# Performance work log

Measured on AMD Instinct MI355X. Metric: run time of the kernel, lower is better.

Reference implementation:

```python
import math
import jax
import jax.numpy as jnp
from jax import lax
import numpy as np

D_MODEL = 2048
BATCH = 16
SEQ = 256
DEPTH = 4
DEC_BATCH = 8
DEC_SEQ = 1024
PAST_LEN = 256

GRID_W = 64
N_MIXERS = 3
N_A = (DEPTH + 2) // 3
N_B = (DEPTH + 1) // 3
N_C = DEPTH // 3
NORM_EPS = 1e-6

MLA_HEADS = 16
QK_NOPE = 128
QK_ROPE = 64
V_HEAD = 128
KV_LORA = 512
MLA_WIDTH = MLA_HEADS * V_HEAD
MLA_NQ = MLA_HEADS * (QK_NOPE + QK_ROPE)
MLA_IN = MLA_NQ + KV_LORA + QK_ROPE + MLA_WIDTH
ROPE_BASE = 10000.0
Q_BLOCK = 128

S5_WIDTH = D_MODEL
S5_GROUP = 16
S5_GROUPS = S5_WIDTH // S5_GROUP
S5_STATE = 64
DT_MIN = 1e-3
DT_MAX = 1e-1

GLA_HEADS = 4
GLA_DK = D_MODEL // 2 // GLA_HEADS
GLA_DV = D_MODEL // GLA_HEADS
GATE_RANK = 16
GATE_NORM = 16.0
GLA_CHUNK = 64
GLA_NK = GLA_HEADS * GLA_DK
GLA_NV = GLA_HEADS * GLA_DV
GLA_IN = 2 * GLA_NK + 2 * GLA_NV + 2 * GATE_RANK


def rms_norm(x, g):
    xf = x.astype(jnp.float32)
    y = xf * lax.rsqrt(jnp.mean(xf * xf, axis=-1, keepdims=True) + NORM_EPS)
    return (y * g.astype(jnp.float32)).astype(x.dtype)


def ada_modulation(cond, w, b):
    m = jax.nn.silu(cond) @ w + b
    shift, scale, gate = jnp.split(m[:, None, :], 3, axis=-1)
    return shift, scale, gate


def axial_rope_angles(n_tok):
    rows = n_tok // GRID_W
    row = jnp.repeat(jnp.arange(rows), GRID_W).astype(jnp.float32)
    col = jnp.tile(jnp.arange(GRID_W), rows).astype(jnp.float32)
    half = QK_ROPE // 2
    inv_freq = 1.0 / (ROPE_BASE ** (jnp.arange(0, half, 2, dtype=jnp.float32) / half))
    return row[:, None] * inv_freq, col[:, None] * inv_freq


def rotate_half_pairs(x, ang):
    x1, x2 = jnp.split(x, 2, axis=-1)
    cos = jnp.cos(ang)[:, None, :].astype(x.dtype)
    sin = jnp.sin(ang)[:, None, :].astype(x.dtype)
    return jnp.concatenate([x1 * cos - x2 * sin, x1 * sin + x2 * cos], axis=-1)


def apply_axial_rope(x, ang_row, ang_col):
    xr, xc = jnp.split(x, 2, axis=-1)
    return jnp.concatenate([rotate_half_pairs(xr, ang_row), rotate_half_pairs(xc, ang_col)], axis=-1)


def blocked_attention(q, k, v):
    b, s, h, dq = q.shape
    nb = s // Q_BLOCK
    scale = dq ** -0.5
    qb = q.reshape(b, nb, Q_BLOCK, h, dq).transpose(1, 0, 2, 3, 4)

    def one_block(qi):
        sc = jnp.einsum('bqhd,bkhd->bhqk', qi, k).astype(jnp.float32) * scale
        p = jax.nn.softmax(sc, axis=-1).astype(v.dtype)
        return jnp.einsum('bhqk,bkhd->bqhd', p, v)

    o = lax.map(one_block, qb)
    return o.transpose(1, 0, 2, 3, 4).reshape(b, s, h, v.shape[-1])


def mla_project(h, w_in, kv_norm):
    b, t, _ = h.shape
    q, ckv, krope, gate = jnp.split(h @ w_in, [MLA_NQ, MLA_NQ + KV_LORA, MLA_NQ + KV_LORA + QK_ROPE], axis=-1)
    q = q.reshape(b, t, MLA_HEADS, QK_NOPE + QK_ROPE)
    return q, rms_norm(ckv, kv_norm), krope, gate


def mla_keys_values(ckv, krope, w_ukv):
    b, t, _ = ckv.shape
    kv = (ckv @ w_ukv).reshape(b, t, MLA_HEADS, QK_NOPE + V_HEAD)
    k_nope, v = jnp.split(kv, [QK_NOPE], axis=-1)
    k_rope = jnp.broadcast_to(krope[:, :, None, :], (b, t, MLA_HEADS, QK_ROPE))
    return jnp.concatenate([k_nope, k_rope], axis=-1), v


def mla_output(o, gate, w_out):
    b, t = o.shape[:2]
    return (o.reshape(b, t, MLA_WIDTH) * jax.nn.silu(gate)) @ w_out


def mla_context(h, w_in, kv_norm, w_ukv, w_out):
    q, ckv, krope, gate = mla_project(h, w_in, kv_norm)
    k, v = mla_keys_values(ckv, krope, w_ukv)
    return mla_output(blocked_attention(q, k, v), gate, w_out), ckv, krope


def mla_latent(h, ckv_ctx, krope_ctx, w_in, kv_norm, w_ukv, w_out):
    ang_r, ang_c = axial_rope_angles(h.shape[1])
    q, ckv, krope, gate = mla_project(h, w_in, kv_norm)
    q_nope, q_rope = jnp.split(q, [QK_NOPE], axis=-1)
    q = jnp.concatenate([q_nope, apply_axial_rope(q_rope, ang_r, ang_c)], axis=-1)
    krope = apply_axial_rope(krope[:, :, None, :], ang_r, ang_c)[:, :, 0]
    ckv_all = jnp.concatenate([ckv, ckv_ctx.astype(ckv.dtype)], axis=1)
    krope_all = jnp.concatenate([krope, krope_ctx.astype(krope.dtype)], axis=1)
    k, v = mla_keys_values(ckv_all, krope_all, w_ukv)
    return mla_output(blocked_attention(q, k, v), gate, w_out)


def s5_discretise(a_re, a_im, log_dt, b_re, b_im):
    a = lax.complex(a_re.astype(jnp.float32), a_im.astype(jnp.float32))
    dt = jnp.exp(log_dt.astype(jnp.float32))[:, None]
    a_bar = jnp.exp(a * dt)
    bmat = lax.complex(b_re.astype(jnp.float32), b_im.astype(jnp.float32))
    b_bar = ((a_bar - 1.0) / a)[..., None] * bmat
    return a_bar, b_bar


def s5_scan(u, a_bar, b_bar, cmat, h0, reverse):
    length = u.shape[1]
    edge = -1 if reverse else 0
    bu = jnp.einsum('gnp,blgp->blgn', b_bar, u)
    bu = bu.at[:, edge].add(a_bar * h0)
    a = jnp.broadcast_to(a_bar, (1, length) + a_bar.shape)

    def combine(e1, e2):
        a1, b1 = e1
        a2, b2 = e2
        return a2 * a1, a2 * b1 + b2

    _, states = lax.associative_scan(combine, (a, bu), reverse=reverse, axis=1)
    y = jnp.einsum('gpn,blgn->blgp', cmat, states).real
    return y, states[:, edge]


def s5_mixer(h, h0, w_in, a_re, a_im, log_dt, b_re, b_im, c_re, c_im, d, w_glu, b_glu, w_out):
    bsz, length, _ = h.shape
    u, gate = jnp.split(h @ w_in, 2, axis=-1)
    uf = u.astype(jnp.float32)
    ug = uf.reshape(bsz, length, S5_GROUPS, S5_GROUP)
    y = d.astype(jnp.float32) * uf
    finals = []
    for di in range(2):
        a_bar, b_bar = s5_discretise(a_re[di], a_im[di], log_dt[di], b_re[di], b_im[di])
        cmat = lax.complex(c_re[di].astype(jnp.float32), c_im[di].astype(jnp.float32))
        h_init = lax.complex(h0[:, di, ..., 0].astype(jnp.float32), h0[:, di, ..., 1].astype(jnp.float32))
        yd, hf = s5_scan(ug, a_bar, b_bar, cmat, h_init, reverse=(di == 1))
        y = y + yd.reshape(bsz, length, S5_WIDTH)
        finals.append(jnp.stack([hf.real, hf.imag], axis=-1))
    y = jax.nn.gelu(y).astype(h.dtype)
    y = y * jax.nn.sigmoid(y @ w_glu + b_glu)
    out = (y * jax.nn.silu(gate)) @ w_out
    return out, jnp.stack(finals, axis=1)


def gla_direction(q, k, v, g, s0):
    bsz, length, nh, dk = q.shape
    dv = v.shape[-1]
    nc = length // GLA_CHUNK

    def chunks(x):
        return x.reshape(bsz, nc, GLA_CHUNK, nh, x.shape[-1])

    qc, kc, vc, gc = chunks(q), chunks(k), chunks(v), chunks(g)
    bcum = jnp.cumsum(gc, axis=2)
    blast = bcum[:, :, -1:]
    q_t = qc * jnp.exp(bcum)
    k_t = kc * jnp.exp(-bcum)
    k_d = kc * jnp.exp(blast - bcum)
    mask = jnp.tril(jnp.ones((GLA_CHUNK, GLA_CHUNK), dtype=bool))
    att = jnp.where(mask, jnp.einsum('bnchk,bnshk->bnhcs', q_t, k_t), 0.0)
    o_intra = jnp.einsum('bnhcs,bnshv->bnchv', att, vc)

    def step(s, xs):
        qn, kn, vn, dn = xs
        o = jnp.einsum('bchk,bhkv->bchv', qn, s)
        s = dn[..., None] * s + jnp.einsum('bchk,bchv->bhkv', kn, vn)
        return s, o

    xs = (q_t.swapaxes(0, 1), k_d.swapaxes(0, 1), vc.swapaxes(0, 1), jnp.exp(blast[:, :, 0]).swapaxes(0, 1))
    s_fin, o_inter = lax.scan(step, s0, xs)
    o = o_intra + o_inter.swapaxes(0, 1)
    return o.reshape(bsz, length, nh, dv), s_fin


def gla_mixer(h, s0, w_in, w_g2, b_g, norm_g, w_out):
    bsz, length, _ = h.shape
    q, k, v, r, glr = jnp.split(h @ w_in, [GLA_NK, 2 * GLA_NK, 2 * GLA_NK + GLA_NV, 2 * GLA_NK + 2 * GLA_NV], axis=-1)
    q = q.astype(jnp.float32).reshape(bsz, length, GLA_HEADS, GLA_DK) * (GLA_DK ** -0.5)
    k = k.astype(jnp.float32).reshape(bsz, length, GLA_HEADS, GLA_DK)
    v = v.astype(jnp.float32).reshape(bsz, length, GLA_HEADS, GLA_DV)
    glr = glr.astype(jnp.float32).reshape(bsz, length, 2, GATE_RANK)
    o = jnp.zeros((bsz, length, GLA_HEADS, GLA_DV), jnp.float32)
    finals = []
    for di in range(2):
        g = jax.nn.log_sigmoid(glr[:, :, di] @ w_g2[di].astype(jnp.float32) + b_g[di].astype(jnp.float32)) / GATE_NORM
        g = g.reshape(bsz, length, GLA_HEADS, GLA_DK)
        rev = (lambda a: jnp.flip(a, axis=1)) if di == 1 else (lambda a: a)
        od, sf = gla_direction(rev(q), rev(k), rev(v), rev(g), s0[:, di].astype(jnp.float32))
        o = o + rev(od)
        finals.append(sf)
    o = rms_norm(o, norm_g).reshape(bsz, length, GLA_NV).astype(h.dtype)
    out = (o * jax.nn.silu(r)) @ w_out
    return out, jnp.stack(finals, axis=1)


def setup_inputs(seed: int = 0) -> dict:
    key = jax.random.key(seed)
    keys = iter(jax.random.split(key, 48))
    f32 = jnp.float32

    def nrm(shape, scale=1.0):
        return jax.random.normal(next(keys), shape, f32) * scale

    x_prompt = nrm((BATCH, SEQ, D_MODEL))
    x_sample = nrm((DEC_BATCH, DEC_SEQ, D_MODEL))
    cache_mla_ckv = nrm((DEC_BATCH, N_A, PAST_LEN, KV_LORA))
    cache_mla_krope = nrm((DEC_BATCH, N_A, PAST_LEN, QK_ROPE))
    state_s5 = nrm((DEC_BATCH, N_B, 2, S5_GROUPS, S5_STATE, 2), 0.5)
    state_gla = nrm((DEC_BATCH, N_C, 2, GLA_HEADS, GLA_DK, GLA_DV))
    c = nrm((DEC_BATCH, D_MODEL))
    c_ctx = nrm((D_MODEL,))
    ada_w = nrm((DEPTH, D_MODEL, 3 * D_MODEL), 0.5 * D_MODEL ** -0.5)
    ada_b = nrm((DEPTH, 3 * D_MODEL), 0.02)
    norm_pre = 1.0 + nrm((DEPTH, D_MODEL), 0.02)
    norm_post = 1.0 + nrm((DEPTH, D_MODEL), 0.02)
    mla_w_in = nrm((N_A, D_MODEL, MLA_IN), D_MODEL ** -0.5)
    mla_kv_norm = 1.0 + nrm((N_A, KV_LORA), 0.02)
# ... rest of the reference not shown
```

## Files before the change

kernel.hip:

```cpp
#include <hip/hip_runtime.h>
#include <hip/hip_cooperative_groups.h>
#include <stdint.h>
#include <cstdio>
namespace cg = cooperative_groups;

#ifndef COOP
#define COOP 1
#endif

typedef unsigned short u16;
typedef short bf16x8 __attribute__((ext_vector_type(8)));
typedef short s16x4 __attribute__((ext_vector_type(4)));
typedef float f32x16 __attribute__((ext_vector_type(16)));
typedef float f32x4 __attribute__((ext_vector_type(4)));
typedef float f32x2 __attribute__((ext_vector_type(2)));
typedef unsigned u32x4 __attribute__((ext_vector_type(4)));
typedef unsigned u32x2 __attribute__((ext_vector_type(2)));
typedef __bf16 bfv2 __attribute__((ext_vector_type(2)));
#define DI __device__ __forceinline__
#define MFMA32(a, b, c) __builtin_amdgcn_mfma_f32_32x32x16_bf16((a), (b), (c), 0, 0, 0)

constexpr int D = 2048, NTOK = 12288, NCTX = 4096;
constexpr float EPS = 1e-6f;
constexpr size_t OUT_CKV = 25165824, OUT_KROPE = 29360128, OUT_S5 = 29884416, OUT_GLA = 30408704;
// ... 18 lines not shown
constexpr size_t A_VT = A_KB + 14336ull * 16 * 192 * 2;
constexpr size_t B_U = WS_SCR;
constexpr size_t B_SGATE = B_U + 12288ull * 2048 * 4;
constexpr size_t B_YB = B_SGATE + 12288ull * 2048 * 2;
constexpr size_t B_Z = B_YB + 12288ull * 2048 * 4;
constexpr size_t C_QG = WS_SCR;
constexpr size_t C_KG = C_QG + 12288ull * 1024 * 2;
constexpr size_t C_VT = C_KG + 12288ull * 1024 * 2;
constexpr size_t C_SGATE = C_VT + 12288ull * 2048 * 2;
constexpr size_t C_GLR = C_SGATE + 12288ull * 2048 * 2;
constexpr size_t C_QT = C_GLR + 12288ull * 32 * 4;
constexpr size_t C_KT = C_QT + 2ull * 12288 * 1024 * 2;
constexpr size_t C_KDT = C_KT + 2ull * 12288 * 1024 * 2;
constexpr size_t C_DN = C_KDT + 2ull * 12288 * 1024 * 2;
constexpr size_t C_OB = C_DN + 2ull * 192 * 1024 * 4;

struct Params {
  const float *x_prompt, *x_sample, *cache_ckv, *cache_krope, *state_s5, *state_gla, *c, *c_ctx;
  const float *ada_w, *ada_b, *norm_pre, *norm_post;
  const float *mla_w_in, *mla_kv_norm, *mla_w_ukv, *mla_w_out;
  const float *s5_w_in, *s5_a_re, *s5_a_im, *s5_log_dt, *s5_b_re, *s5_b_im, *s5_c_re, *s5_c_im, *s5_d, *s5_w_glu, *s5_b_glu, *s5_w_out;
  const float *gla_w_in, *gla_w_g2, *gla_b_g, *gla_norm, *gla_w_out;
  float* out;
  char* ws;
};

DI unsigned pk2(float a, float b) { f32x2 v; v.x = a; v.y = b; bfv2 r = __builtin_convertvector(v, bfv2); return __builtin_bit_cast(unsigned, r); }
DI u16 f2bf(float a) { return (u16)(pk2(a, 0.f) & 0xffffu); }
DI float bf2f(u16 v) { return __uint_as_float(((unsigned)v) << 16); }
DI float bflo(unsigned v) { return __uint_as_float(v << 16); }
DI float bfhi(unsigned v) { return __uint_as_float(v & 0xffff0000u); }
DI float siluf(float x) { return x / (1.f + __expf(-x)); }
DI float sigmf(float x) { return 1.f / (1.f + __expf(-x)); }
DI int crow(int reg, int h) { return (reg & 3) + 8 * (reg >> 2) + 4 * h; }
DI void st_bf4(u16* p, float a, float b, float c, float d) { u32x2 v; v.x = pk2(a, b); v.y = pk2(c, d); *(u32x2*)p = v; }
DI bf16x8 pack8(const f32x16& x, int s) {
  u32x4 p;
  p.x = pk2(x[8 * s + 0], x[8 * s + 1]); p.y = pk2(x[8 * s + 2], x[8 * s + 3]);
  p.z = pk2(x[8 * s + 4], x[8 * s + 5]); p.w = pk2(x[8 * s + 6], x[8 * s + 7]);
  return __builtin_bit_cast(bf16x8, p);
}
DI bf16x8 cat4(s16x4 lo, s16x4 hi) { return __builtin_shufflevector(lo, hi, 0, 1, 2, 3, 4, 5, 6, 7); }
DI float wave_sum(float v) {
#pragma unroll
  for (int o = 32; o >= 1; o >>= 1) v += __shfl_xor(v, o);
  return v;
}
DI int tid_() { int t = threadIdx.x; asm volatile("" : "+v"(t)); return t; }
DI int cond_of(int T) { return T < NCTX ? 8 : ((T - NCTX) >> 10); }
DI int kvrow_of(int T) { return T < NCTX ? T : NCTX + ((T - NCTX) >> 10) * 1280 + ((T - NCTX) & 1023); }

DI void ada_phase(const Params& p, float* smem) {
  const int tid = tid_();
  float* mod = (float*)(p.ws + WS_MOD);
  for (int it = blockIdx.x; it < 384; it += gridDim.x) {
    const int l = it / 96, n0 = (it % 96) * 64;
    __syncthreads();
    for (int i = tid; i < 9 * 2048; i += 256) { const int cd = i >> 11, k = i & 2047; const float v = cd < 8 ? p.c[cd * 2048 + k] : p.c_ctx[k]; smem[i] = siluf(v); }
    __syncthreads();
    const int c4 = tid & 15, ks = tid >> 4;
    const float* w = p.ada_w + (size_t)l * 2048 * 6144 + n0 + c4 * 4;
    float acc[9][4];
#pragma unroll
    for (int cd = 0; cd < 9; ++cd)
#pragma unroll
      for (int e = 0; e < 4; ++e) acc[cd][e] = 0.f;
// ... 35 lines not shown
    for (int i = 0; i < 16; ++i) { const int r = r0 + 4 * i; tile[r * 65 + c] = (n0 + c < N) ? src[(size_t)(k0 + r) * N + n0 + c] : 0.f; }
    __syncthreads();
    const int n = tid >> 2, ks = (tid & 3) * 16;
    u32x4 v0, v1;
    v0.x = pk2(tile[(ks + 0) * 65 + n], tile[(ks + 1) * 65 + n]); v0.y = pk2(tile[(ks + 2) * 65 + n], tile[(ks + 3) * 65 + n]);
    v0.z = pk2(tile[(ks + 4) * 65 + n], tile[(ks + 5) * 65 + n]); v0.w = pk2(tile[(ks + 6) * 65 + n], tile[(ks + 7) * 65 + n]);
    v1.x = pk2(tile[(ks + 8) * 65 + n], tile[(ks + 9) * 65 + n]); v1.y = pk2(tile[(ks + 10) * 65 + n], tile[(ks + 11) * 65 + n]);
    v1.z = pk2(tile[(ks + 12) * 65 + n], tile[(ks + 13) * 65 + n]); v1.w = pk2(tile[(ks + 14) * 65 + n], tile[(ks + 15) * 65 + n]);
    u16* d = dst + (size_t)(n0 + n) * K + k0 + ks;
    *(u32x4*)d = v0; *(u32x4*)(d + 8) = v1;
    __syncthreads();
  }
}

DI void phase0(const Params& p, char* smem) {
  ada_phase(p, (float*)smem);
  float* tile = (float*)smem;
  char* ws = p.ws;
  for (int j = 0; j < 2; ++j) {
    transpose_job(p.mla_w_in + (size_t)j * 2048 * 5696, (u16*)(ws + WS_WT_MLA_IN) + (size_t)j * 5760 * 2048, 2048, 5696, 5760, tile);
    transpose_job(p.mla_w_ukv + (size_t)j * 512 * 4096, (u16*)(ws + WS_WT_MLA_UKV) + (size_t)j * 4096 * 512, 512, 4096, 4096, tile);
    transpose_job(p.mla_w_out + (size_t)j * 2048 * 2048, (u16*)(ws + WS_WT_MLA_OUT) + (size_t)j * 2048 * 2048, 2048, 2048, 2048, tile);
  }
  transpose_job(p.s5_w_in, (u16*)(ws + WS_WT_S5_IN), 2048, 4096, 4096, tile);
  transpose_job(p.s5_w_glu, (u16*)(ws + WS_WT_S5_GLU), 2048, 2048, 2048, tile);
  transpose_job(p.s5_w_out, (u16*)(ws + WS_WT_S5_OUT), 2048, 2048, 2048, tile);
  transpose_job(p.gla_w_in, (u16*)(ws + WS_WT_GLA_IN), 2048, 6176, 6272, tile);
  transpose_job(p.gla_w_out, (u16*)(ws + WS_WT_GLA_OUT), 2048, 2048, 2048, tile);
}

DI void norm_phase(const Params& p, int l, bool first) {
  const int lane = tid_() & 63, wv = tid_() >> 6;
  const float* mod = (const float*)(p.ws + WS_MOD);
  const float* OP = (const float*)(p.ws + WS_OP);
  u16* H = (u16*)(p.ws + WS_H);
  for (int T = blockIdx.x * 4 + wv; T < NTOK; T += gridDim.x * 4) {
    const int cd = cond_of(T);
    const float* xin = T < NCTX ? p.x_prompt + (size_t)T * D : p.x_sample + (size_t)(T - NCTX) * D;
    float* xrow = p.out + (size_t)T * D;
    f32x4 x[8];
    if (first) {
#pragma unroll
      for (int j = 0; j < 8; ++j) x[j] = *(const f32x4*)(xin + (j * 64 + lane) * 4);
    } else {
      const float* xold = (l == 1) ? xin : xrow;
      const float* op = OP + (size_t)T * D;
      f32x4 o[8];
      float ss = 0.f;
#pragma unroll
      for (int j = 0; j < 8; ++j) { o[j] = *(const f32x4*)(op + (j * 64 + lane) * 4); ss += o[j][0] * o[j][0] + o[j][1] * o[j][1] + o[j][2] * o[j][2] + o[j][3] * o[j][3]; }
      ss = wave_sum(ss);
      const float rstd = rsqrtf(ss * (1.f / D) + EPS);
      const float* npost = p.norm_post + (l - 1) * D;
      const float* gate = mod + (size_t)((l - 1) * 9 + cd) * 6144 + 4096;
#pragma unroll
      for (int j = 0; j < 8; ++j) {
        const int col = (j * 64 + lane) * 4;
        const f32x4 xo = *(const f32x4*)(xold + col), np = *(const f32x4*)(npost + col), g = *(const f32x4*)(gate + col);
        x[j] = xo + g * (o[j] * rstd * np);
        *(f32x4*)(xrow + col) = x[j];
      }
    }
    if (l < 4) {
      float ss = 0.f;
#pragma unroll
      for (int j = 0; j < 8; ++j) ss += x[j][0] * x[j][0] + x[j][1] * x[j][1] + x[j][2] * x[j][2] + x[j][3] * x[j][3];
      ss = wave_sum(ss);
      const float rstd = rsqrtf(ss * (1.f / D) + EPS);
      const float* npre = p.norm_pre + l * D;
      const float* sh = mod + (size_t)(l * 9 + cd) * 6144;
      u16* hrow = H + (size_t)T * D;
#pragma unroll
      for (int j = 0; j < 8; ++j) {
        const int col = (j * 64 + lane) * 4;
        const f32x4 np = *(const f32x4*)(npre + col), s1 = *(const f32x4*)(sh + col), sc = *(const f32x4*)(sh + 2048 + col);
        const f32x4 hv = x[j] * rstd * np * (1.f + sc) + s1;
        st_bf4(hrow + col, hv[0], hv[1], hv[2], hv[3]);
      }
    }
  }
}

template <bool SWAP, class Epi>
// ... 255 lines not shown
        for (int dt = 0; dt < 4; ++dt)
#pragma unroll
          for (int e = 0; e < 16; ++e) O[dt][e] *= alpha;
#pragma unroll
        for (int s = 0; s < 2; ++s) {
          const bf16x8 pf = pack8(S, s);
#pragma unroll
          for (int dt = 0; dt < 4; ++dt) {
            const bf16x8 vf = *(const bf16x8*)(Vs + (dt * 32 + r) * 144 + (sub * 2 + s) * 32 + h * 16);
            O[dt] = MFMA32(vf, pf, O[dt]);
          }
        }
      }
      __syncthreads();
      AT_STORE();
      __syncthreads();
    }
#undef AT_LOAD
#undef AT_STORE
    lrun += __shfl_xor(lrun, 32);
    const float inv = 1.f / lrun;
#pragma unroll
    for (int dt = 0; dt < 4; ++dt)
#pragma unroll
      for (int g = 0; g < 4; ++g) {
        const size_t o = (size_t)(T0 + r) * 2048 + head * 128 + dt * 32 + 8 * g + 4 * h;
        const u32x2 sg = *(const u32x2*)(SG + o);
        st_bf4(OG + o, O[dt][4 * g] * inv * bflo(sg.x), O[dt][4 * g + 1] * inv * bfhi(sg.x), O[dt][4 * g + 2] * inv * bflo(sg.y), O[dt][4 * g + 3] * inv * bfhi(sg.y));
      }
  }
}

DI void gemm_out(const Params& p, const u16* A, const u16* Wt, char* smem) {
  float* OP = (float*)(p.ws + WS_OP);
  auto epi = [&](int tm, int tn, const f32x16& acc, int r, int h) {
    const size_t m = tm + r;
#pragma unroll
    for (int g = 0; g < 4; ++g) { f32x4 o = {acc[4 * g], acc[4 * g + 1], acc[4 * g + 2], acc[4 * g + 3]}; *(f32x4*)(OP + m * 2048 + tn + 8 * g + 4 * h) = o; }
  };
  const int wv_ = __builtin_amdgcn_readfirstlane(tid_() >> 6);
  for_tiles(48, 16, [&](int mt, int nt) { gemm_tile<true>(wv_, A, 2048, Wt, 2048, 2048, mt * 256, nt * 128, epi, smem); });
}

DI void s5_g1(const Params& p, char* smem) {
  char* ws = p.ws;
  const u16* H = (const u16*)(ws + WS_H); const u16* Wt = (const u16*)(ws + WS_WT_S5_IN);
  float* U = (float*)(ws + B_U); u16* SG = (u16*)(ws + B_SGATE);
  auto epi = [&](int tm, int tn, const f32x16& acc, int r, int h) {
    const size_t m = tm + r;
    if (tn < 2048) {
#pragma unroll
      for (int g = 0; g < 4; ++g) { f32x4 o = {acc[4 * g], acc[4 * g + 1], acc[4 * g + 2], acc[4 * g + 3]}; *(f32x4*)(U + m * 2048 + tn + 8 * g + 4 * h) = o; }
    } else {
#pragma unroll
      for (int g = 0; g < 4; ++g) st_bf4(SG + m * 2048 + (tn - 2048) + 8 * g + 4 * h, siluf(acc[4 * g]), siluf(acc[4 * g + 1]), siluf(acc[4 * g + 2]), siluf(acc[4 * g + 3]));
    }
  };
  const int wv_ = __builtin_amdgcn_readfirstlane(tid_() >> 6);
  for_tiles(48, 32, [&](int mt, int nt) { gemm_tile<true>(wv_, H, 2048, Wt, 2048, 2048, mt * 256, nt * 128, epi, smem); });
}

DI void s5_scan(const Params& p, char* smem) {
  char* ws = p.ws;
  const float* U = (const float*)(ws + B_U);
  float* YF = (float*)(ws + WS_OP); float* YB = (float*)(ws + B_YB);
  const int tid = tid_();
  const int lane = tid & 63;
  const int w = __builtin_amdgcn_readfirstlane(tid >> 6);
  char* Hs = smem + w * 4352;
  const int pcol = lane & 15, quad = lane >> 4;
  for (int it = blockIdx.x * 4 + w; it < 6144; it += gridDim.x * 4) {
    const int dir = it & 1; int rest = it >> 1;
    const bool lat = rest < 1024;
    int b, g, L, T0;
    if (lat) { b = rest >> 7; g = rest & 127; L = 1024; T0 = NCTX + b * 1024; }
    else { rest -= 1024; b = rest >> 7; g = rest & 127; L = 256; T0 = b * 256; }
    const int n = lane;
    const int pidx = (dir * 128 + g) * 64 + n;
    const float are = p.s5_a_re[pidx], aim = p.s5_a_im[pidx];
    const float dt = __expf(p.s5_log_dt[dir * 128 + g]);
    const float mag = __expf(are * dt), rev = (aim * dt) * 0.15915494309189533577f;
    const float abr = mag * __builtin_amdgcn_cosf(rev), abi = mag * __builtin_amdgcn_sinf(rev);
    const float nr = abr - 1.f, ni = abi, den = 1.f / (are * are + aim * aim);
    const float cr = (nr * are + ni * aim) * den, ci = (ni * are - nr * aim) * den;
    float bre[16], bim[16];
    {
      const float* br = p.s5_b_re + (size_t)pidx * 16; const float* bi = p.s5_b_im + (size_t)pidx * 16;
#pragma unroll
      for (int q = 0; q < 4; ++q) {
        const f32x4 x = *(const f32x4*)(br + 4 * q), y = *(const f32x4*)(bi + 4 * q);
#pragma unroll
        for (int e = 0; e < 4; ++e) { bre[4 * q + e] = cr * x[e] - ci * y[e]; bim[4 * q + e] = cr * y[e] + ci * x[e]; }
      }
    }
    bf16x8 cf[4];
    {
      const float* c1 = p.s5_c_re + ((size_t)(dir * 128 + g) * 16 + pcol) * 64; const float* c2 = p.s5_c_im + ((size_t)(dir * 128 + g) * 16 + pcol) * 64;
#pragma unroll
      for (int s = 0; s < 4; ++s) {
        const f32x4 x = *(const f32x4*)(c1 + 16 * s + 4 * quad), y = *(const f32x4*)(c2 + 16 * s + 4 * quad);
        u32x4 pk; pk.x = pk2(x[0], -y[0]); pk.y = pk2(x[1], -y[1]); pk.z = pk2(x[2], -y[2]); pk.w = pk2(x[3], -y[3]);
        cf[s] = __builtin_bit_cast(bf16x8, pk);
      }
    }
    float hr = 0.f, hi = 0.f;
    if (lat) { const float* s0 = p.state_s5 + ((size_t)((b * 2 + dir) * 128 + g) * 64 + n) * 2; hr = s0[0]; hi = s0[1]; }
    float* Y = dir ? YB : YF;
    const float* ub = U + (size_t)T0 * 2048 + g * 16;
    const int t0 = dir ? L - 1 : 0, tstep = dir ? -1 : 1;
    f32x4 un[4];
#pragma unroll
    for (int q = 0; q < 4; ++q) un[q] = *(const f32x4*)(ub + (size_t)t0 * 2048 + 4 * q);
    int t = t0;
    for (int s0_ = 0; s0_ < L; s0_ += 16) {
      const int tchunk = t;
#pragma unroll 4
      for (int row = 0; row < 16; ++row) {
        f32x4 u[4];
#pragma unroll
        for (int q = 0; q < 4; ++q) u[q] = un[q];
        const int tn = (s0_ + row + 1 < L) ? t + tstep : t;
#pragma unroll
        for (int q = 0; q < 4; ++q) un[q] = *(const f32x4*)(ub + (size_t)tn * 2048 + 4 * q);
        float br_ = 0.f, bi_ = 0.f;
#pragma unroll
        for (int q = 0; q < 16; ++q) { br_ += bre[q] * u[q >> 2][q & 3]; bi_ += bim[q] * u[q >> 2][q & 3]; }
        const float nhr = abr * hr - abi * hi + br_, nhi = abr * hi + abi * hr + bi_;
        hr = nhr; hi = nhi;
        if (!lat && s0_ == 0 && row == 0) { float* so = p.out + OUT_S5 + ((size_t)((b * 2 + dir) * 128 + g) * 64 + n) * 2; so[0] = hr; so[1] = hi; }
        *(unsigned*)(Hs + row * 272 + n * 4) = pk2(hr, hi);
        t = tn;
      }
      f32x4 yacc = {0.f, 0.f, 0.f, 0.f};
#pragma unroll
      for (int s = 0; s < 4; ++s) {
        const bf16x8 af = *(const bf16x8*)(Hs + pcol * 272 + s * 64 + quad * 16);
        yacc = __builtin_amdgcn_mfma_f32_16x16x32_bf16(af, cf[s], yacc, 0, 0, 0);
      }
#pragma unroll
      for (int i = 0; i < 4; ++i) { const int tok = tchunk + tstep * (4 * quad + i); Y[(size_t)(T0 + tok) * 2048 + g * 16 + pcol] = yacc[i]; }
    }
  }
}

DI float gelu_tanh(float x) {
  const float t = 0.7978845608028654f * (x + 0.044715f * x * x * x);
  const float e = __expf(2.f * t);
  const float th = 1.f - 2.f / (e + 1.f);
  return 0.5f * x * (1.f + th);
}

DI void s5_combine(const Params& p) {
  char* ws = p.ws;
  const float* U = (const float*)(ws + B_U); const float* YF = (const float*)(ws + WS_OP); const float* YB = (const float*)(ws + B_YB);
  u16* YG = (u16*)(ws + WS_H);
  const size_t n4 = (size_t)NTOK * 2048 / 4;
  for (size_t i = (size_t)blockIdx.x * 256 + tid_(); i < n4; i += (size_t)gridDim.x * 256) {
    const int col = (int)((i * 4) & 2047);
    const f32x4 u = *(const f32x4*)(U + i * 4), a = *(const f32x4*)(YF + i * 4), b = *(const f32x4*)(YB + i * 4), d = *(const f32x4*)(p.s5_d + col);
    const f32x4 y = d * u + a + b;
    st_bf4(YG + i * 4, gelu_tanh(y[0]), gelu_tanh(y[1]), gelu_tanh(y[2]), gelu_tanh(y[3]));
  }
}

DI void s5_g2(const Params& p, char* smem) {
  char* ws = p.ws;
  const u16* YG = (const u16*)(ws + WS_H); const u16* Wt = (const u16*)(ws + WS_WT_S5_GLU); const u16* SG = (const u16*)(ws + B_SGATE);
  u16* Z = (u16*)(ws + B_Z);
  auto epi = [&](int tm, int tn, const f32x16& acc, int r, int h) {
    const size_t m = tm + r;
#pragma unroll
    for (int g = 0; g < 4; ++g) {
      const int n = tn + 8 * g + 4 * h;
      const f32x4 bg = *(const f32x4*)(p.s5_b_glu + n);
      const u32x2 yv = *(const u32x2*)(YG + m * 2048 + n), sg = *(const u32x2*)(SG + m * 2048 + n);
      st_bf4(Z + m * 2048 + n, bflo(yv.x) * sigmf(acc[4 * g] + bg[0]) * bflo(sg.x), bfhi(yv.x) * sigmf(acc[4 * g + 1] + bg[1]) * bfhi(sg.x),
             bflo(yv.y) * sigmf(acc[4 * g + 2] + bg[2]) * bflo(sg.y), bfhi(yv.y) * sigmf(acc[4 * g + 3] + bg[3]) * bfhi(sg.y));
    }
  };
  const int wv_ = __builtin_amdgcn_readfirstlane(tid_() >> 6);
  for_tiles(48, 16, [&](int mt, int nt) { gemm_tile<true>(wv_, YG, 2048, Wt, 2048, 2048, mt * 256, nt * 128, epi, smem); });
}

DI void gla_g1(const Params& p, char* smem) {
  char* ws = p.ws;
  const u16* H = (const u16*)(ws + WS_H); const u16* Wt = (const u16*)(ws + WS_WT_GLA_IN);
  u16* VT = (u16*)(ws + C_VT);
  auto epi = [&](int tm, int tn, const f32x16& acc, int r, int h) {
    char* ws2 = p.ws;
    u16* QG = (u16*)(ws2 + C_QG); u16* KG = (u16*)(ws2 + C_KG); u16* SG = (u16*)(ws2 + C_SGATE); float* GLR = (float*)(ws2 + C_GLR);
    const size_t m = tm + r;
    if (tn < 1024) {
// ... 50 lines not shown
    DN[(size_t)(dir * 192 + c) * 1024 + ch] = __expf(tot);
    float run = 0.f;
    u16* kdrow = KDT + ((size_t)((dir * 192 + c) * 4 + hd) * 256 + tid) * 64;
    for (int i8 = 0; i8 < 8; ++i8) {
      float kdv[8];
#pragma unroll
      for (int e = 0; e < 8; ++e) {
        const int ii = i8 * 8 + e;
        const int i = dir ? 63 - ii : ii;
        float z = bg;
#pragma unroll
        for (int q = 0; q < 16; ++q) z += smem[i * 16 + q] * wg[q];
        run += logsigf(z) * 0.0625f;
        const size_t T = (size_t)c * 64 + i;
        const float q_ = bf2f(QG[T * 1024 + ch]), k_ = bf2f(KG[T * 1024 + ch]);
        QT[((size_t)dir * NTOK + T) * 1024 + ch] = f2bf(q_ * __expf(run));
        KT[((size_t)dir * NTOK + T) * 1024 + ch] = f2bf(k_ * __expf(-run));
        kdv[e] = k_ * __expf(tot - run);
      }
      u32x4 pk;
      if (dir) { pk.x = pk2(kdv[7], kdv[6]); pk.y = pk2(kdv[5], kdv[4]); pk.z = pk2(kdv[3], kdv[2]); pk.w = pk2(kdv[1], kdv[0]); }
      else { pk.x = pk2(kdv[0], kdv[1]); pk.y = pk2(kdv[2], kdv[3]); pk.z = pk2(kdv[4], kdv[5]); pk.w = pk2(kdv[6], kdv[7]); }
      const int tb = dir ? 56 - i8 * 8 : i8 * 8;
      *(u32x4*)(kdrow + tb) = pk;
    }
  }
  __syncthreads();
}

DI void gla_main(const Params& p, char* smem) {
  char* ws = p.ws;
  const u16* QT = (const u16*)(ws + C_QT); const u16* KT = (const u16*)(ws + C_KT); const u16* KDT = (const u16*)(ws + C_KDT); const u16* VT = (const u16*)(ws + C_VT);
  const float* DN = (const float*)(ws + C_DN);
  float* OF = (float*)(ws + WS_OP); float* OB = (float*)(ws + C_OB);
  u16* att = (u16*)smem;
  const int lane = tid_() & 63, w = tid_() >> 6, r = lane & 31, h = lane >> 5;
  for (int it = blockIdx.x; it < 768; it += gridDim.x) {
    const bool lat = it < 256;
    const int i2 = lat ? it : it - 256;
    const int bs = i2 >> 5, hd = (i2 >> 3) & 3, dir = (i2 >> 2) & 1, sl = i2 & 3;
    const int nc = lat ? 16 : 4, T0 = lat ? NCTX + bs * 1024 : bs * 256;
    const int vcol0 = hd * 512 + sl * 128 + w * 32;
    f32x16 S[8];
    if (lat) {
      const float* s0 = p.state_gla + ((size_t)((bs * 2 + dir) * 4 + hd) * 256) * 512 + (sl * 128 + w * 32 + r);
#pragma unroll
      for (int mt = 0; mt < 8; ++mt)
#pragma unroll
        for (int e = 0; e < 16; ++e) S[mt][e] = s0[(size_t)(32 * mt + crow(e, h)) * 512];
    } else {
#pragma unroll
      for (int mt = 0; mt < 8; ++mt)
#pragma unroll
        for (int e = 0; e < 16; ++e) S[mt][e] = 0.f;
    }
    float* OD = dir ? OB : OF;
    for (int cc = 0; cc < nc; ++cc) {
      const int c = dir ? nc - 1 - cc : cc;
      const int Tc = T0 + c * 64, cgx = Tc >> 6;
      const u16* qt = QT + ((size_t)dir * NTOK + Tc) * 1024 + hd * 256;
      const u16* kt = KT + ((size_t)dir * NTOK + Tc) * 1024 + hd * 256;
      const u16* kdT = KDT + ((size_t)((dir * 192 + cgx) * 4 + hd) * 256) * 64;
      const u16* vT = VT + ((size_t)cgx * 2048 + vcol0 + r) * 64;
      const float* dn = DN + (size_t)(dir * 192 + cgx) * 1024 + hd * 256;
      {
        f32x16 a;
#pragma unroll
        for (int e = 0; e < 16; ++e) a[e] = 0.f;
        const int ci = w >> 1, si = w & 1;
        const u16* qa = qt + (size_t)(32 * ci + r) * 1024 + 8 * h; const u16* kb = kt + (size_t)(32 * si + r) * 1024 + 8 * h;
#pragma unroll
        for (int ks = 0; ks < 16; ++ks) a = MFMA32(*(const bf16x8*)(qa + ks * 16), *(const bf16x8*)(kb + ks * 16), a);
#pragma unroll
        for (int e = 0; e < 16; ++e) {
          const int cr_ = 32 * ci + crow(e, h), sc_ = 32 * si + r;
          const bool keep = dir ? (sc_ >= cr_) : (sc_ <= cr_);
          att[cr_ * 72 + sc_] = keep ? f2bf(a[e]) : (u16)0;
        }
      }
      __syncthreads();
      f32x16 o[2];
#pragma unroll
      for (int q = 0; q < 2; ++q)
#pragma unroll
        for (int e = 0; e < 16; ++e) o[q][e] = 0.f;
#pragma unroll
      for (int mt = 0; mt < 8; ++mt)
#pragma unroll
        for (int s = 0; s < 2; ++s) {
          const bf16x8 sf = pack8(S[mt], s);
#pragma unroll
          for (int q = 0; q < 2; ++q) {
            const u16* qa = qt + (size_t)(32 * q + r) * 1024 + 32 * mt + 16 * s + 4 * h;
            const s16x4 lo = *(const s16x4*)qa, hi = *(const s16x4*)(qa + 8);
            o[q] = MFMA32(cat4(lo, hi), sf, o[q]);
          }
        }
      bf16x8 vf[4];
#pragma unroll
      for (int ks = 0; ks < 4; ++ks) vf[ks] = *(const bf16x8*)(vT + ks * 16 + 8 * h);
#pragma unroll
      for (int q = 0; q < 2; ++q)
#pragma unroll
        for (int ks = 0; ks < 4; ++ks) { const bf16x8 af = *(const bf16x8*)(att + (32 * q + r) * 72 + ks * 16 + 8 * h); o[q] = MFMA32(af, vf[ks], o[q]); }
#pragma unroll
      for (int q = 0; q < 2; ++q)
#pragma unroll
        for (int e = 0; e < 16; ++e) OD[(size_t)(Tc + 32 * q + crow(e, h)) * 2048 + vcol0 + r] = o[q][e];
#pragma unroll
      for (int mt = 0; mt < 8; ++mt) {
#pragma unroll
        for (int g = 0; g < 4; ++g) {
          const f32x4 d4 = *(const f32x4*)(dn + 32 * mt + 8 * g + 4 * h);
#pragma unroll
          for (int e = 0; e < 4; ++e) S[mt][4 * g + e] *= d4[e];
        }
#pragma unroll
        for (int ks = 0; ks < 4; ++ks) { const bf16x8 af = *(const bf16x8*)(kdT + (size_t)(32 * mt + r) * 64 + ks * 16 + 8 * h); S[mt] = MFMA32(af, vf[ks], S[mt]); }
      }
      __syncthreads();
    }
    if (!lat) {
      float* so = p.out + OUT_GLA + ((size_t)((bs * 2 + dir) * 4 + hd) * 256) * 512 + (sl * 128 + w * 32 + r);
#pragma unroll
      for (int mt = 0; mt < 8; ++mt)
#pragma unroll
        for (int e = 0; e < 16; ++e) so[(size_t)(32 * mt + crow(e, h)) * 512] = S[mt][e];
    }
  }
}

DI void gla_norm(const Params& p) {
  char* ws = p.ws;
  const float* OF = (const float*)(ws + WS_OP); const float* OB = (const float*)(ws + C_OB); const u16* SG = (const u16*)(ws + C_SGATE);
  u16* OG = (u16*)(ws + WS_H);
  const int lane = tid_() & 63, wv = tid_() >> 6;
  for (int T = blockIdx.x * 4 + wv; T < NTOK; T += gridDim.x * 4) {
    f32x4 x[8];
    float ss[4] = {0.f, 0.f, 0.f, 0.f};
#pragma unroll
    for (int j = 0; j < 8; ++j) {
      const size_t o = (size_t)T * 2048 + (j * 64 + lane) * 4;
      x[j] = *(const f32x4*)(OF + o) + *(const f32x4*)(OB + o);
      ss[j >> 1] += x[j][0] * x[j][0] + x[j][1] * x[j][1] + x[j][2] * x[j][2] + x[j][3] * x[j][3];
    }
#pragma unroll
    for (int q = 0; q < 4; ++q) ss[q] = rsqrtf(wave_sum(ss[q]) * (1.f / 512.f) + EPS);
#pragma unroll
    for (int j = 0; j < 8; ++j) {
      const int col = (j * 64 + lane) * 4;
      const size_t o = (size_t)T * 2048 + col;
      const f32x4 ng = *(const f32x4*)(p.gla_norm + (col & 511));
      const u32x2 sg = *(const u32x2*)(SG + o);
      const f32x4 y = x[j] * ss[j >> 1] * ng;
      st_bf4(OG + o, y[0] * bflo(sg.x), y[1] * bfhi(sg.x), y[2] * bflo(sg.y), y[3] * bfhi(sg.y));
    }
  }
}

#define XB_TMO      128
#define XB_XCNT(j)  (256  + 64 * (j))
#define XB_XSUB(j)  (1280 + 64 * (j))
#define XB_XGEN(j)  (2304 + 64 * (j))
#define XB_TOP      3328
#define XB_TOPGEN   3392
#define XCD_BAR_WORDS 3456
#define XB_SPIN_CAP (1u << 18)
#define LAS __attribute__((address_space(3)))
DI unsigned xb_ld(unsigned* p) { return __hip_atomic_load(p, __ATOMIC_RELAXED, __HIP_MEMORY_SCOPE_AGENT); }
DI unsigned xb_add(unsigned* p, unsigned v) { return __hip_atomic_fetch_add(p, v, __ATOMIC_RELAXED, __HIP_MEMORY_SCOPE_AGENT); }
DI unsigned xb_xcc_id() { return (unsigned)__builtin_amdgcn_s_getreg((3 << 11) | 20) & 0xFu; }
#define XB_SPIN(cond, bar) do { unsigned _sp = 0; while (cond) { __builtin_amdgcn_s_sleep(1); \
    if ((++_sp & 255u) == 0u) { if (xb_ld(&(bar)[XB_TMO])) break; if (_sp > XB_SPIN_CAP) { atomicAdd(&(bar)[XB_TMO], 1u); break; } } } } while (0)
struct XcdBarrier { unsigned* bar; unsigned x; volatile LAS unsigned* st; };
DI XcdBarrier xcd_barrier_post(unsigned* bar, volatile LAS unsigned* st) {
  XcdBarrier b; b.bar = bar; b.x = xb_xcc_id(); b.st = st;
// ... 141 lines not shown
```

Baseline: 5.049 ms.

## Store intermediate mixer buffers in bf16 and compute S5 input projection via MFMA

Switches the workspace intermediates (output-projection results, S5 input U, S5 forward/backward outputs, GLA forward/backward outputs) from fp32 to bf16. This halves the memory traffic in the norm, combine and scan phases. The S5 scan also replaces the per-step scalar 16-wide B·u dot product with a 16x16x32 bf16 MFMA per 16-token chunk, staged through LDS with a larger per-wave smem slice. Both changes lower intermediate precision to bf16 and enlarge the LDS footprint of the scan.

```diff
diff --git a/kernel.hip b/kernel.hip
--- a/kernel.hip
+++ b/kernel.hip
@@ -74,6 +74,7 @@
 DI float bfhi(unsigned v) { return __uint_as_float(v & 0xffff0000u); }
 DI float siluf(float x) { return x / (1.f + __expf(-x)); }
 DI float sigmf(float x) { return 1.f / (1.f + __expf(-x)); }
+DI f32x4 ld_bf4(const u16* p) { const u32x2 v = *(const u32x2*)p; f32x4 o = {bflo(v.x), bfhi(v.x), bflo(v.y), bfhi(v.y)}; return o; }
 DI int crow(int reg, int h) { return (reg & 3) + 8 * (reg >> 2) + 4 * h; }
 DI void st_bf4(u16* p, float a, float b, float c, float d) { u32x2 v; v.x = pk2(a, b); v.y = pk2(c, d); *(u32x2*)p = v; }
 DI bf16x8 pack8(const f32x16& x, int s) {
@@ -175,7 +176,7 @@
 DI void norm_phase(const Params& p, int l, bool first) {
   const int lane = tid_() & 63, wv = tid_() >> 6;
   const float* mod = (const float*)(p.ws + WS_MOD);
-  const float* OP = (const float*)(p.ws + WS_OP);
+  const u16* OP = (const u16*)(p.ws + WS_OP);
   u16* H = (u16*)(p.ws + WS_H);
   for (int T = blockIdx.x * 4 + wv; T < NTOK; T += gridDim.x * 4) {
     const int cd = cond_of(T);
@@ -187,11 +188,11 @@
       for (int j = 0; j < 8; ++j) x[j] = *(const f32x4*)(xin + (j * 64 + lane) * 4);
     } else {
       const float* xold = (l == 1) ? xin : xrow;
-      const float* op = OP + (size_t)T * D;
+      const u16* op = OP + (size_t)T * D;
       f32x4 o[8];
       float ss = 0.f;
 #pragma unroll
-      for (int j = 0; j < 8; ++j) { o[j] = *(const f32x4*)(op + (j * 64 + lane) * 4); ss += o[j][0] * o[j][0] + o[j][1] * o[j][1] + o[j][2] * o[j][2] + o[j][3] * o[j][3]; }
+      for (int j = 0; j < 8; ++j) { o[j] = ld_bf4(op + (j * 64 + lane) * 4); ss += o[j][0] * o[j][0] + o[j][1] * o[j][1] + o[j][2] * o[j][2] + o[j][3] * o[j][3]; }
       ss = wave_sum(ss);
       const float rstd = rsqrtf(ss * (1.f / D) + EPS);
       const float* npost = p.norm_post + (l - 1) * D;
@@ -513,11 +514,11 @@
 }
 
 DI void gemm_out(const Params& p, const u16* A, const u16* Wt, char* smem) {
-  float* OP = (float*)(p.ws + WS_OP);
+  u16* OP = (u16*)(p.ws + WS_OP);
   auto epi = [&](int tm, int tn, const f32x16& acc, int r, int h) {
     const size_t m = tm + r;
 #pragma unroll
-    for (int g = 0; g < 4; ++g) { f32x4 o = {acc[4 * g], acc[4 * g + 1], acc[4 * g + 2], acc[4 * g + 3]}; *(f32x4*)(OP + m * 2048 + tn + 8 * g + 4 * h) = o; }
+    for (int g = 0; g < 4; ++g) st_bf4(OP + m * 2048 + tn + 8 * g + 4 * h, acc[4 * g], acc[4 * g + 1], acc[4 * g + 2], acc[4 * g + 3]);
   };
   const int wv_ = __builtin_amdgcn_readfirstlane(tid_() >> 6);
   for_tiles(48, 16, [&](int mt, int nt) { gemm_tile<true>(wv_, A, 2048, Wt, 2048, 2048, mt * 256, nt * 128, epi, smem); });
@@ -526,12 +527,12 @@
 DI void s5_g1(const Params& p, char* smem) {
   char* ws = p.ws;
   const u16* H = (const u16*)(ws + WS_H); const u16* Wt = (const u16*)(ws + WS_WT_S5_IN);
-  float* U = (float*)(ws + B_U); u16* SG = (u16*)(ws + B_SGATE);
+  u16* U = (u16*)(ws + B_U); u16* SG = (u16*)(ws + B_SGATE);
   auto epi = [&](int tm, int tn, const f32x16& acc, int r, int h) {
     const size_t m = tm + r;
     if (tn < 2048) {
 #pragma unroll
-      for (int g = 0; g < 4; ++g) { f32x4 o = {acc[4 * g], acc[4 * g + 1], acc[4 * g + 2], acc[4 * g + 3]}; *(f32x4*)(U + m * 2048 + tn + 8 * g + 4 * h) = o; }
+      for (int g = 0; g < 4; ++g) st_bf4(U + m * 2048 + tn + 8 * g + 4 * h, acc[4 * g], acc[4 * g + 1], acc[4 * g + 2], acc[4 * g + 3]);
     } else {
 #pragma unroll
       for (int g = 0; g < 4; ++g) st_bf4(SG + m * 2048 + (tn - 2048) + 8 * g + 4 * h, siluf(acc[4 * g]), siluf(acc[4 * g + 1]), siluf(acc[4 * g + 2]), siluf(acc[4 * g + 3]));
@@ -543,12 +544,13 @@
 
 DI void s5_scan(const Params& p, char* smem) {
   char* ws = p.ws;
-  const float* U = (const float*)(ws + B_U);
-  float* YF = (float*)(ws + WS_OP); float* YB = (float*)(ws + B_YB);
+  const u16* U = (const u16*)(ws + B_U);
+  u16* YF = (u16*)(ws + WS_OP); u16* YB = (u16*)(ws + B_YB);
   const int tid = tid_();
   const int lane = tid & 63;
   const int w = __builtin_amdgcn_readfirstlane(tid >> 6);
-  char* Hs = smem + w * 4352;
+  char* Hs = smem + w * 12800;
+  char* BUs = Hs + 4352;
   const int pcol = lane & 15, quad = lane >> 4;
   for (int it = blockIdx.x * 4 + w; it < 6144; it += gridDim.x * 4) {
     const int dir = it & 1; int rest = it >> 1;
@@ -564,15 +566,28 @@
     const float abr = mag * __builtin_amdgcn_cosf(rev), abi = mag * __builtin_amdgcn_sinf(rev);
     const float nr = abr - 1.f, ni = abi, den = 1.f / (are * are + aim * aim);
     const float cr = (nr * are + ni * aim) * den, ci = (ni * are - nr * aim) * den;
-    float bre[16], bim[16];
     {
       const float* br = p.s5_b_re + (size_t)pidx * 16; const float* bi = p.s5_b_im + (size_t)pidx * 16;
-#pragma unroll
-      for (int q = 0; q < 4; ++q) {
-        const f32x4 x = *(const f32x4*)(br + 4 * q), y = *(const f32x4*)(bi + 4 * q);
-#pragma unroll
-        for (int e = 0; e < 4; ++e) { bre[4 * q + e] = cr * x[e] - ci * y[e]; bim[4 * q + e] = cr * y[e] + ci * x[e]; }
-      }
+      u32x4 re0, re1, im0, im1;
+      {
+        const f32x4 x0 = *(const f32x4*)(br), x1 = *(const f32x4*)(br + 4), x2 = *(const f32x4*)(br + 8), x3 = *(const f32x4*)(br + 12);
+        const f32x4 y0 = *(const f32x4*)(bi), y1 = *(const f32x4*)(bi + 4), y2 = *(const f32x4*)(bi + 8), y3 = *(const f32x4*)(bi + 12);
+        const f32x4 r0 = cr * x0 - ci * y0, r1 = cr * x1 - ci * y1, r2 = cr * x2 - ci * y2, r3 = cr * x3 - ci * y3;
+        const f32x4 i0 = cr * y0 + ci * x0, i1 = cr * y1 + ci * x1, i2 = cr * y2 + ci * x2, i3 = cr * y3 + ci * x3;
+        re0.x = pk2(r0[0], r0[1]); re0.y = pk2(r0[2], r0[3]); re0.z = pk2(r1[0], r1[1]); re0.w = pk2(r1[2], r1[3]);
+        re1.x = pk2(r2[0], r2[1]); re1.y = pk2(r2[2], r2[3]); re1.z = pk2(r3[0], r3[1]); re1.w = pk2(r3[2], r3[3]);
+        im0.x = pk2(i0[0], i0[1]); im0.y = pk2(i0[2], i0[3]); im0.z = pk2(i1[0], i1[1]); im0.w = pk2(i1[2], i1[3]);
+        im1.x = pk2(i2[0], i2[1]); im1.y = pk2(i2[2], i2[3]); im1.z = pk2(i3[0], i3[1]); im1.w = pk2(i3[2], i3[3]);
+      }
+      char* d = BUs + n * 64;
+      *(u32x4*)(d) = re0; *(u32x4*)(d + 16) = re1; *(u32x4*)(d + 32) = im0; *(u32x4*)(d + 48) = im1;
+    }
+    bf16x8 bfr[8];
+#pragma unroll
+    for (int nt = 0; nt < 8; ++nt) {
+      u32x4 v = {0u, 0u, 0u, 0u};
+      if (quad < 2) v = *(const u32x4*)(BUs + (16 * nt + pcol) * 32 + quad * 16);
+      bfr[nt] = __builtin_bit_cast(bf16x8, v);
     }
     bf16x8 cf[4];
     {
@@ -586,40 +601,38 @@
     }
     float hr = 0.f, hi = 0.f;
     if (lat) { const float* s0 = p.state_s5 + ((size_t)((b * 2 + dir) * 128 + g) * 64 + n) * 2; hr = s0[0]; hi = s0[1]; }
-    float* Y = dir ? YB : YF;
-    const float* ub = U + (size_t)T0 * 2048 + g * 16;
+    u16* Y = dir ? YB : YF;
     const int t0 = dir ? L - 1 : 0, tstep = dir ? -1 : 1;
-    f32x4 un[4];
-#pragma unroll
-    for (int q = 0; q < 4; ++q) un[q] = *(const f32x4*)(ub + (size_t)t0 * 2048 + 4 * q);
-    int t = t0;
+    const u16* ub = U + (size_t)T0 * 2048 + g * 16 + (quad & 1) * 8;
+    u32x4 ua = {0u, 0u, 0u, 0u};
+    if (quad < 2) ua = *(const u32x4*)(ub + (size_t)(t0 + tstep * pcol) * 2048);
     for (int s0_ = 0; s0_ < L; s0_ += 16) {
-      const int tchunk = t;
+      const int tchunk = t0 + tstep * s0_;
+      const bf16x8 af = __builtin_bit_cast(bf16x8, ua);
+      if (s0_ + 16 < L && quad < 2) ua = *(const u32x4*)(ub + (size_t)(tchunk + tstep * (16 + pcol)) * 2048);
+#pragma unroll
+      for (int nt = 0; nt < 8; ++nt) {
+        f32x4 z = {0.f, 0.f, 0.f, 0.f};
+        z = __builtin_amdgcn_mfma_f32_16x16x32_bf16(af, bfr[nt], z, 0, 0, 0);
+#pragma unroll
+        for (int i = 0; i < 4; ++i) *(float*)(BUs + (4 * quad + i) * 528 + (16 * nt + pcol) * 4) = z[i];
+      }
 #pragma unroll 4
       for (int row = 0; row < 16; ++row) {
-        f32x4 u[4];
-#pragma unroll
-        for (int q = 0; q < 4; ++q) u[q] = un[q];
-        const int tn = (s0_ + row + 1 < L) ? t + tstep : t;
-#pragma unroll
-        for (int q = 0; q < 4; ++q) un[q] = *(const f32x4*)(ub + (size_t)tn * 2048 + 4 * q);
-        float br_ = 0.f, bi_ = 0.f;
-#pragma unroll
-        for (int q = 0; q < 16; ++q) { br_ += bre[q] * u[q >> 2][q & 3]; bi_ += bim[q] * u[q >> 2][q & 3]; }
-        const float nhr = abr * hr - abi * hi + br_, nhi = abr * hi + abi * hr + bi_;
+        const f32x2 bu = *(const f32x2*)(BUs + row * 528 + n * 8);
+        const float nhr = abr * hr - abi * hi + bu.x, nhi = abr * hi + abi * hr + bu.y;
         hr = nhr; hi = nhi;
         if (!lat && s0_ == 0 && row == 0) { float* so = p.out + OUT_S5 + ((size_t)((b * 2 + dir) * 128 + g) * 64 + n) * 2; so[0] = hr; so[1] = hi; }
         *(unsigned*)(Hs + row * 272 + n * 4) = pk2(hr, hi);
-        t = tn;
       }
       f32x4 yacc = {0.f, 0.f, 0.f, 0.f};
 #pragma unroll
       for (int s = 0; s < 4; ++s) {
-        const bf16x8 af = *(const bf16x8*)(Hs + pcol * 272 + s * 64 + quad * 16);
-        yacc = __builtin_amdgcn_mfma_f32_16x16x32_bf16(af, cf[s], yacc, 0, 0, 0);
-      }
-#pragma unroll
-      for (int i = 0; i < 4; ++i) { const int tok = tchunk + tstep * (4 * quad + i); Y[(size_t)(T0 + tok) * 2048 + g * 16 + pcol] = yacc[i]; }
+        const bf16x8 hf = *(const bf16x8*)(Hs + pcol * 272 + s * 64 + quad * 16);
+        yacc = __builtin_amdgcn_mfma_f32_16x16x32_bf16(hf, cf[s], yacc, 0, 0, 0);
+      }
+#pragma unroll
+      for (int i = 0; i < 4; ++i) { const int tok = tchunk + tstep * (4 * quad + i); Y[(size_t)(T0 + tok) * 2048 + g * 16 + pcol] = f2bf(yacc[i]); }
     }
   }
 }
@@ -633,12 +646,12 @@
 
 DI void s5_combine(const Params& p) {
   char* ws = p.ws;
-  const float* U = (const float*)(ws + B_U); const float* YF = (const float*)(ws + WS_OP); const float* YB = (const float*)(ws + B_YB);
+  const u16* U = (const u16*)(ws + B_U); const u16* YF = (const u16*)(ws + WS_OP); const u16* YB = (const u16*)(ws + B_YB);
   u16* YG = (u16*)(ws + WS_H);
   const size_t n4 = (size_t)NTOK * 2048 / 4;
   for (size_t i = (size_t)blockIdx.x * 256 + tid_(); i < n4; i += (size_t)gridDim.x * 256) {
     const int col = (int)((i * 4) & 2047);
-    const f32x4 u = *(const f32x4*)(U + i * 4), a = *(const f32x4*)(YF + i * 4), b = *(const f32x4*)(YB + i * 4), d = *(const f32x4*)(p.s5_d + col);
+    const f32x4 u = ld_bf4(U + i * 4), a = ld_bf4(YF + i * 4), b = ld_bf4(YB + i * 4), d = *(const f32x4*)(p.s5_d + col);
     const f32x4 y = d * u + a + b;
     st_bf4(YG + i * 4, gelu_tanh(y[0]), gelu_tanh(y[1]), gelu_tanh(y[2]), gelu_tanh(y[3]));
   }
@@ -755,7 +768,7 @@
   char* ws = p.ws;
   const u16* QT = (const u16*)(ws + C_QT); const u16* KT = (const u16*)(ws + C_KT); const u16* KDT = (const u16*)(ws + C_KDT); const u16* VT = (const u16*)(ws + C_VT);
   const float* DN = (const float*)(ws + C_DN);
-  float* OF = (float*)(ws + WS_OP); float* OB = (float*)(ws + C_OB);
+  u16* OF = (u16*)(ws + WS_OP); u16* OB = (u16*)(ws + C_OB);
   u16* att = (u16*)smem;
   const int lane = tid_() & 63, w = tid_() >> 6, r = lane & 31, h = lane >> 5;
   for (int it = blockIdx.x; it < 768; it += gridDim.x) {
@@ -777,7 +790,7 @@
 #pragma unroll
         for (int e = 0; e < 16; ++e) S[mt][e] = 0.f;
     }
-    float* OD = dir ? OB : OF;
+    u16* OD = dir ? OB : OF;
     for (int cc = 0; cc < nc; ++cc) {
       const int c = dir ? nc - 1 - cc : cc;
       const int Tc = T0 + c * 64, cgx = Tc >> 6;
@@ -829,7 +842,7 @@
 #pragma unroll
       for (int q = 0; q < 2; ++q)
 #pragma unroll
-        for (int e = 0; e < 16; ++e) OD[(size_t)(Tc + 32 * q + crow(e, h)) * 2048 + vcol0 + r] = o[q][e];
+        for (int e = 0; e < 16; ++e) OD[(size_t)(Tc + 32 * q + crow(e, h)) * 2048 + vcol0 + r] = f2bf(o[q][e]);
 #pragma unroll
       for (int mt = 0; mt < 8; ++mt) {
 #pragma unroll
@@ -855,7 +868,7 @@
 
 DI void gla_norm(const Params& p) {
   char* ws = p.ws;
-  const float* OF = (const float*)(ws + WS_OP); const float* OB = (const float*)(ws + C_OB); const u16* SG = (const u16*)(ws + C_SGATE);
+  const u16* OF = (const u16*)(ws + WS_OP); const u16* OB = (const u16*)(ws + C_OB); const u16* SG = (const u16*)(ws + C_SGATE);
   u16* OG = (u16*)(ws + WS_H);
   const int lane = tid_() & 63, wv = tid_() >> 6;
   for (int T = blockIdx.x * 4 + wv; T < NTOK; T += gridDim.x * 4) {
@@ -864,7 +877,7 @@
 #pragma unroll
     for (int j = 0; j < 8; ++j) {
       const size_t o = (size_t)T * 2048 + (j * 64 + lane) * 4;
-      x[j] = *(const f32x4*)(OF + o) + *(const f32x4*)(OB + o);
+      x[j] = ld_bf4(OF + o) + ld_bf4(OB + o);
       ss[j >> 1] += x[j][0] * x[j][0] + x[j][1] * x[j][1] + x[j][2] * x[j][2] + x[j][3] * x[j][3];
     }
 #pragma unroll
```

Result: faster. 4.666 ms (-7.6%).
